# Kernel tuning notes

Hardware: AMD Instinct MI355X
Metric: run time of the kernel (lower is better)

## Reference

```python
"""Hybrid YOCO-style decoder trunk: RG-LRU layers (self-decoder) followed by forgetting-attention layers (cross-decoder).

Inputs:  x (BATCH, SEQ, D_MODEL) float32 residual stream, mem (BATCH, 256, D_MODEL) float32 memory tokens, plus weights.
Output:  (BATCH, SEQ, D_MODEL).
Layers 0..N_A-1 (mixer A): RMSNorm -> one combined projection [lru-x | lru-gate | mem-query] -> causal conv4 + RG-LRU (gelu gated)
  in parallel with 4-head memory cross-attention -> concat -> one output projection -> residual; RMSNorm -> PEER -> residual.
After the last A layer (including its PEER): one shared K / V / forget-gate projection of the stream (QK-normed keys,
  cumulative log forget gates), reused by every B layer.
Layers N_A..DEPTH-1 (mixer B): RMSNorm -> one combined projection [fox-query | mem-query] -> causal forgetting attention
  against the shared K/V in 128-query blocks, in parallel with memory cross-attention -> concat -> one output projection
  -> residual; RMSNorm -> PEER -> residual.
"""
import jax, jax.numpy as jnp
from jax import lax

D_MODEL = 2048
BATCH = 4
SEQ = 4096
DEPTH = 2

HEAD_DIM = 128
MIX_WIDTH = D_MODEL
MEM_WIDTH = D_MODEL // 4
N_MEM_HEADS = MEM_WIDTH // HEAD_DIM
N_MEM = 256
LRU_WIDTH = MIX_WIDTH - MEM_WIDTH
N_LRU_BLOCKS = LRU_WIDTH // HEAD_DIM
FOX_WIDTH = MIX_WIDTH - MEM_WIDTH
N_FOX_HEADS = FOX_WIDTH // HEAD_DIM
CONV_WIDTH = 4
LRU_C = 8.0
BLOCK_Q = 128
PEER_HEADS = 8
N_KEYS = 128
N_EXPERTS = N_KEYS * N_KEYS
PEER_TOPK = 16
D_QUERY = 256
PEER_HALF = D_QUERY // 2
PEER_CHUNK = 128
N_A_LAYERS = (DEPTH + 1) // 2
N_B_LAYERS = DEPTH // 2
RMS_EPS = 1e-6


def rmsnorm(x, g):
    xf = x.astype(jnp.float32)
    y = xf * lax.rsqrt(jnp.mean(xf * xf, axis=-1, keepdims=True) + RMS_EPS)
    return (y * g.astype(jnp.float32)).astype(x.dtype)


def causal_conv(x, w, b):
    c = x.shape[-1]
    y = lax.conv_general_dilated(x, w[:, None, :], window_strides=(1,), padding=((CONV_WIDTH - 1, 0),),
                                 dimension_numbers=('NWC', 'WIO', 'NWC'), feature_group_count=c)
    return y + b


def rg_lru(x, gate_w, gate_b, lam):
    b_, s_, c_ = x.shape
    xb = x.reshape(b_, s_, N_LRU_BLOCKS, HEAD_DIM)
    gates = (jnp.einsum('bsnc,ncg->bsng', xb, gate_w) + gate_b).astype(jnp.float32)
    r = jax.nn.sigmoid(gates[..., :HEAD_DIM]).reshape(b_, s_, c_)
    i = jax.nn.sigmoid(gates[..., HEAD_DIM:]).reshape(b_, s_, c_)
    log_a = -LRU_C * r * jax.nn.softplus(-lam.astype(jnp.float32))
    a = jnp.exp(log_a)
    u = jnp.sqrt(-jnp.expm1(2.0 * log_a)) * (i * x.astype(jnp.float32))

    def combine(left, right):
        a1, b1 = left
        a2, b2 = right
        return a1 * a2, a2 * b1 + b2

    _, h = lax.associative_scan(combine, (a, u), axis=1)
    return h.astype(x.dtype)


def mem_attention(qm, mem_n, w_kv, q_g, k_g):
    b_, s_, _ = qm.shape
    kv = mem_n @ w_kv
    k = rmsnorm(kv[..., :MEM_WIDTH].reshape(b_, N_MEM, N_MEM_HEADS, HEAD_DIM), k_g)
    v = kv[..., MEM_WIDTH:].reshape(b_, N_MEM, N_MEM_HEADS, HEAD_DIM)
    q = rmsnorm(qm.reshape(b_, s_, N_MEM_HEADS, HEAD_DIM), q_g)
    s = jnp.einsum('bshd,bmhd->bhsm', q, k).astype(jnp.float32) * (HEAD_DIM ** -0.5)
    p = jax.nn.softmax(s, axis=-1)
    o = jnp.einsum('bhsm,bmhd->bshd', p.astype(v.dtype), v)
    return o.reshape(b_, s_, MEM_WIDTH)


def shared_kv(x, norm_g, w_kvf, b_f, k_g):
    b_, s_, _ = x.shape
    z = rmsnorm(x, norm_g) @ w_kvf
    k = rmsnorm(z[..., :FOX_WIDTH].reshape(b_, s_, N_FOX_HEADS, HEAD_DIM), k_g)
    v = z[..., FOX_WIDTH:2 * FOX_WIDTH].reshape(b_, s_, N_FOX_HEADS, HEAD_DIM)
    log_f = jax.nn.log_sigmoid((z[..., 2 * FOX_WIDTH:] + b_f).astype(jnp.float32))
    c = jnp.cumsum(log_f, axis=1).transpose(0, 2, 1)
    return k, v, c


def forgetting_attention(q, k, v, c):
    b_, s_, h_, d_ = q.shape
    n_blocks = s_ // BLOCK_Q
    qb = q.reshape(b_, n_blocks, BLOCK_Q, h_, d_).transpose(1, 0, 2, 3, 4)
    cb = c.reshape(b_, h_, n_blocks, BLOCK_Q).transpose(2, 0, 1, 3)
    key_pos = jnp.arange(s_)

    def one_block(args):
        qi, ci, blk = args
        s = jnp.einsum('bqhd,bkhd->bhqk', qi, k).astype(jnp.float32) * (HEAD_DIM ** -0.5)
        s = s + ci[..., :, None] - c[:, :, None, :]
        q_pos = blk * BLOCK_Q + jnp.arange(BLOCK_Q)
        mask = key_pos[None, :] <= q_pos[:, None]
        s = jnp.where(mask, s, -jnp.inf)
        p = jax.nn.softmax(s, axis=-1)
        return jnp.einsum('bhqk,bkhd->bqhd', p.astype(v.dtype), v)

    out = lax.map(one_block, (qb, cb, jnp.arange(n_blocks)))
    return out.transpose(1, 0, 2, 3, 4).reshape(b_, s_, h_ * d_)


def peer(h, w_q, subkeys, u, v):
    b_, s_, d_ = h.shape
    t_ = b_ * s_
    hf = h.reshape(t_, d_)
    q = (hf @ w_q).reshape(t_, PEER_HEADS, 2, PEER_HALF)
    scores = jnp.einsum('thpc,hpkc->thpk', q, subkeys).astype(jnp.float32)
    top_s, top_i = lax.top_k(scores, PEER_TOPK)
    cand_s = top_s[:, :, 0, :, None] + top_s[:, :, 1, None, :]
    cand_i = top_i[:, :, 0, :, None] * N_KEYS + top_i[:, :, 1, None, :]
    best_s, best_j = lax.top_k(cand_s.reshape(t_, PEER_HEADS, PEER_TOPK * PEER_TOPK), PEER_TOPK)
    idx = jnp.take_along_axis(cand_i.reshape(t_, PEER_HEADS, PEER_TOPK * PEER_TOPK), best_j, axis=-1)
    g = jax.nn.softmax(best_s, axis=-1).astype(h.dtype)
    n_sel = PEER_HEADS * PEER_TOPK
    n_chunks = t_ // PEER_CHUNK

    def one_chunk(args):
        xc, ic, gc = args
        act = jax.nn.gelu(jnp.einsum('ced,cd->ce', u[ic], xc))
        return jnp.einsum('ce,ced->cd', gc * act, v[ic])

    out = lax.map(one_chunk, (hf.reshape(n_chunks, PEER_CHUNK, d_),
                              idx.reshape(n_chunks, PEER_CHUNK, n_sel),
                              g.reshape(n_chunks, PEER_CHUNK, n_sel)))
    return out.reshape(b_, s_, d_)


def setup_inputs(seed: int = 0) -> dict:
    key = jax.random.key(seed)
    ks = jax.random.split(key, 32)
    f32 = jnp.float32
    nrm = lambda k, shape, scale: jax.random.normal(k, shape, f32) * scale
    gain = lambda k, shape: 1.0 + 0.02 * jax.random.normal(k, shape, f32)
    a0 = jax.random.uniform(ks[8], (N_A_LAYERS, LRU_WIDTH), f32, 0.9, 0.999) ** (1.0 / LRU_C)
    return {
        "x": nrm(ks[0], (BATCH, SEQ, D_MODEL), 1.0),
        "mem": nrm(ks[1], (BATCH, N_MEM, D_MODEL), 1.0),
        "a_norm_g": gain(ks[2], (N_A_LAYERS, D_MODEL)),
        "a_w_in": nrm(ks[3], (N_A_LAYERS, D_MODEL, 2 * LRU_WIDTH + MEM_WIDTH), D_MODEL ** -0.5),
        "a_conv_w": nrm(ks[4], (N_A_LAYERS, CONV_WIDTH, LRU_WIDTH), CONV_WIDTH ** -0.5),
        "a_conv_b": nrm(ks[5], (N_A_LAYERS, LRU_WIDTH), 0.02),
        "a_gate_w": nrm(ks[6], (N_A_LAYERS, N_LRU_BLOCKS, HEAD_DIM, 2 * HEAD_DIM), HEAD_DIM ** -0.5),
        "a_gate_b": nrm(ks[7], (N_A_LAYERS, N_LRU_BLOCKS, 2 * HEAD_DIM), 0.02),
        "a_lambda": jnp.log(a0) - jnp.log1p(-a0),
        "a_w_out": nrm(ks[9], (N_A_LAYERS, MIX_WIDTH, D_MODEL), MIX_WIDTH ** -0.5),
        "s_norm_g": gain(ks[10], (D_MODEL,)),
        "s_w_kvf": nrm(ks[11], (D_MODEL, 2 * FOX_WIDTH + N_FOX_HEADS), D_MODEL ** -0.5),
        "s_b_f": 2.0 + 0.5 * jax.random.normal(ks[12], (N_FOX_HEADS,), f32),
        "s_k_norm_g": gain(ks[13], (HEAD_DIM,)),
        "b_norm_g": gain(ks[14], (N_B_LAYERS, D_MODEL)),
        "b_w_in": nrm(ks[15], (N_B_LAYERS, D_MODEL, FOX_WIDTH + MEM_WIDTH), D_MODEL ** -0.5),
        "b_q_norm_g": gain(ks[16], (N_B_LAYERS, HEAD_DIM)),
        "b_w_out": nrm(ks[17], (N_B_LAYERS, MIX_WIDTH, D_MODEL), MIX_WIDTH ** -0.5),
        "m_norm_g": gain(ks[18], (DEPTH, D_MODEL)),
        "m_w_kv": nrm(ks[19], (DEPTH, D_MODEL, 2 * MEM_WIDTH), D_MODEL ** -0.5),
        "m_q_norm_g": gain(ks[20], (DEPTH, HEAD_DIM)),
        "m_k_norm_g": gain(ks[21], (DEPTH, HEAD_DIM)),
        "p_norm_g": gain(ks[22], (DEPTH, D_MODEL)),
        "p_w_q": nrm(ks[23], (DEPTH, D_MODEL, PEER_HEADS * D_QUERY), D_MODEL ** -0.5),
        "p_subkeys": nrm(ks[24], (DEPTH, PEER_HEADS, 2, N_KEYS, PEER_HALF), PEER_HALF ** -0.5),
        "p_u": nrm(ks[25], (DEPTH, N_EXPERTS, D_MODEL), D_MODEL ** -0.5),
        "p_v": nrm(ks[26], (DEPTH, N_EXPERTS, D_MODEL), (PEER_HEADS * PEER_TOPK) ** -0.5),
    }


def reference(x, mem, a_norm_g, a_w_in, a_conv_w, a_conv_b, a_gate_w, a_gate_b, a_lambda, a_w_out,
              s_norm_g, s_w_kvf, s_b_f, s_k_norm_g, b_norm_g, b_w_in, b_q_norm_g, b_w_out,
              m_norm_g, m_w_kv, m_q_norm_g, m_k_norm_g, p_norm_g, p_w_q, p_subkeys, p_u, p_v):
    b_, s_, _ = x.shape
    k_sh = v_sh = c_sh = None
    for layer in range(DEPTH):
        mem_n = rmsnorm(mem, m_norm_g[layer])
        if layer < N_A_LAYERS:
            i = layer
            z = rmsnorm(x, a_norm_g[i]) @ a_w_in[i]
            xb = causal_conv(z[..., :LRU_WIDTH], a_conv_w[i], a_conv_b[i])
            yb = z[..., LRU_WIDTH:2 * LRU_WIDTH]
            qm = z[..., 2 * LRU_WIDTH:]
            main = rg_lru(xb, a_gate_w[i], a_gate_b[i], a_lambda[i]) * jax.nn.gelu(yb)
            w_out = a_w_out[i]
        else:
            if layer == N_A_LAYERS:
                k_sh, v_sh, c_sh = shared_kv(x, s_norm_g, s_w_kvf, s_b_f, s_k_norm_g)
            j = layer - N_A_LAYERS
            z = rmsnorm(x, b_norm_g[j]) @ b_w_in[j]
            q = rmsnorm(z[..., :FOX_WIDTH].reshape(b_, s_, N_FOX_HEADS, HEAD_DIM), b_q_norm_g[j])
            qm = z[..., FOX_WIDTH:]
            main = forgetting_attention(q, k_sh, v_sh, c_sh)
            w_out = b_w_out[j]
        mo = mem_attention(qm, mem_n, m_w_kv[layer], m_q_norm_g[layer], m_k_norm_g[layer])
        x = x + jnp.concatenate([main, mo], axis=-1) @ w_out
        x = x + peer(rmsnorm(x, p_norm_g[layer]), p_w_q[layer], p_subkeys[layer], p_u[layer], p_v[layer])
    return x
```

## Files before the change

### kernel.hip

```cpp
#include <hip/hip_runtime.h>
#include <hip/hip_cooperative_groups.h>
#include <cstdio>
#include <cstdint>
namespace cg = cooperative_groups;

#define LAS __attribute__((address_space(3)))
#define GAS __attribute__((address_space(1)))
typedef unsigned short bf16_t;
typedef short bf16x8 __attribute__((ext_vector_type(8)));
typedef short s16x4 __attribute__((ext_vector_type(4)));
typedef float f32x4 __attribute__((ext_vector_type(4)));
typedef float f32x2 __attribute__((ext_vector_type(2)));
typedef float f32x16 __attribute__((ext_vector_type(16)));
typedef unsigned u32x4 __attribute__((ext_vector_type(4)));
typedef unsigned u32x2 __attribute__((ext_vector_type(2)));
typedef _Float16 h2 __attribute__((ext_vector_type(2)));

constexpr int NB = 4, SEQ = 4096, T = NB * SEQ, DM = 2048, LRU = 1536, MEMW = 512, NMEM = 256, NH = 12, HD = 128;
constexpr int NIN0 = 3584, NL1 = 5120, NEXP = 16384, NMROW = NB * NMEM;
constexpr float EPS = 1e-6f;
constexpr int NTHREADS = 512, NWAVES = 8;

constexpr size_t MiB = 1u << 20;
constexpr size_t O_CTL = 0;
// ... 225 lines not shown
        } else if (mode == EM_MKV) {
#pragma unroll
            for (int ai = 0; ai < 2; ++ai)
#pragma unroll
                for (int m = 0; m < 4; ++m) { const int row = row0 + ai * 128 + m * 16;
#pragma unroll
                    for (int bj = 0; bj < 2; ++bj) { const f32x4 v0 = acc[ai][bj][m][0], v1 = acc[ai][bj][m][1];
                        st8(o16 + (size_t)row * NL1 + u.pn * 256 + bj * 128 + cin, v0, v1);
                        if (u.pn < 2) { float s = sq8(v0, v1); s = xsum16(s); s = xsum32(s);
                            if (fq == 0) ssq[(size_t)row * 112 + (u.pn * 2 + bj) * 4 + wc] = s; } } }
        } else if (mode == EM_GATE) {
            const int ch = u.pn * 128 + cin;
            const GAS bf16_t* xc = (const GAS bf16_t*)(ws + O_XC); GAS _Float16* LA = (GAS _Float16*)(ws + O_AA); GAS _Float16* UH = (GAS _Float16*)(ws + O_UU);
            const GAS float* spl = (const GAS float*)(ws + O_SPL) + ch; const GAS float* gb = gate_b + u.pn * 256 + cin;
#pragma unroll
            for (int n = 0; n < 2; ++n) {
                const f32x4 sp = *(const GAS f32x4*)(spl + 4 * n), br = *(const GAS f32x4*)(gb + 4 * n), bi = *(const GAS f32x4*)(gb + 128 + 4 * n);
#pragma unroll
                for (int ai = 0; ai < 2; ++ai)
#pragma unroll
                    for (int m = 0; m < 4; ++m) { const int row = row0 + ai * 128 + m * 16;
                        const u32x2 xw = *(const GAS u32x2*)(xc + (size_t)row * LRU + ch + 4 * n);
                        const f32x4 xv = {bf_lo(xw.x), bf_hi(xw.x), bf_lo(xw.y), bf_hi(xw.y)};
                        float lav[4], uvv[4];
#pragma unroll
                        for (int j = 0; j < 4; ++j) { const float r = sigmoidf_(acc[ai][0][m][n][j] + br[j]), ig = sigmoidf_(acc[ai][1][m][n][j] + bi[j]);
                            const float la = -8.f * r * sp[j];
                            lav[j] = la; uvv[j] = __builtin_amdgcn_sqrtf(one_minus_exp(2.f * la)) * (ig * xv[j]); }
                        { const h2 l0 = {(_Float16)lav[0], (_Float16)lav[1]}, l1 = {(_Float16)lav[2], (_Float16)lav[3]}, u0 = {(_Float16)uvv[0], (_Float16)uvv[1]}, u1 = {(_Float16)uvv[2], (_Float16)uvv[3]};
                          *(GAS u32x2*)(LA + (size_t)row * LRU + ch + 4 * n) = (u32x2){__builtin_bit_cast(unsigned, l0), __builtin_bit_cast(unsigned, l1)};
                          *(GAS u32x2*)(UH + (size_t)row * LRU + ch + 4 * n) = (u32x2){__builtin_bit_cast(unsigned, u0), __builtin_bit_cast(unsigned, u1)}; } }
            }
        } else if (mode == EM_RES) {
            GAS bf16_t* xs = (GAS bf16_t*)(ws + O_XS16); GAS float* rowss = (GAS float*)(ws + O_ROWSS);
#pragma unroll
            for (int ai = 0; ai < 2; ++ai)
#pragma unroll
                for (int m = 0; m < 4; ++m) { const int row = row0 + ai * 128 + m * 16; float s = 0.f;
#pragma unroll
                    for (int bj = 0; bj < 2; ++bj) { const size_t off = (size_t)row * DM + u.pn * 256 + bj * 128 + cin;
                        f32x4 r0, r1;
                        if (resid) { r0 = *(const GAS f32x4*)(resid + off); r1 = *(const GAS f32x4*)(resid + off + 4); }
                        else { const u32x4 w = *(const GAS u32x4*)(xs + off); r0 = (f32x4){bf_lo(w.x), bf_hi(w.x), bf_lo(w.y), bf_hi(w.y)}; r1 = (f32x4){bf_lo(w.z), bf_hi(w.z), bf_lo(w.w), bf_hi(w.w)}; }
                        const f32x4 v0 = acc[ai][bj][m][0] + r0, v1 = acc[ai][bj][m][1] + r1;
                        st8(xs + off, v0, v1); s += sq8(v0, v1); }
                    s = xsum16(s); s = xsum32(s);
                    if (fq == 0) rowss[(size_t)row * 32 + u.pn * 4 + wc] = s; }
        } else if (mode == EM_PQ) {
            const GAS float* rowss = (const GAS float*)(ws + O_ROWSS);
#pragma unroll
            for (int ai = 0; ai < 2; ++ai)
#pragma unroll
                for (int m = 0; m < 4; ++m) { const int row = row0 + ai * 128 + m * 16;
                    const f32x4 p0 = *(const GAS f32x4*)(rowss + (size_t)row * 32 + fq * 8), p1 = *(const GAS f32x4*)(rowss + (size_t)row * 32 + fq * 8 + 4);
                    float s = (p0[0] + p0[1]) + (p0[2] + p0[3]) + (p1[0] + p1[1]) + (p1[2] + p1[3]); s = xsum16(s); s = xsum32(s);
                    const float r = rsqrtf(s * (1.f / DM) + EPS);
#pragma unroll
                    for (int bj = 0; bj < 2; ++bj) st8(o16 + (size_t)row * DM + u.pn * 256 + bj * 128 + cin, acc[ai][bj][m][0] * r, acc[ai][bj][m][1] * r); }
        } else {
            const GAS float* rsp = (const GAS float*)(ws + O_RSP); GAS bf16_t* zl1 = (GAS bf16_t*)(ws + O_ZL1); GAS float* ssl1 = (GAS float*)(ws + O_SSL1);
            const int slot0 = u.pn < 6 ? u.pn * 2 : (u.pn >= 12 ? 12 + (u.pn - 12) * 2 : -1);
#pragma unroll
            for (int ai = 0; ai < 2; ++ai)
#pragma unroll
                for (int m = 0; m < 4; ++m) { const int row = row0 + ai * 128 + m * 16;
                    const f32x4 q0 = *(const GAS f32x4*)(rsp + (size_t)row * 8), q1 = *(const GAS f32x4*)(rsp + (size_t)row * 8 + 4);
                    const float r = rsqrtf(((q0[0] + q0[1]) + (q0[2] + q0[3]) + (q1[0] + q1[1]) + (q1[2] + q1[3])) * (1.f / DM) + EPS);
#pragma unroll
                    for (int bj = 0; bj < 2; ++bj) { const f32x4 v0 = acc[ai][bj][m][0] * r, v1 = acc[ai][bj][m][1] * r;
                        st8(zl1 + (size_t)row * NL1 + u.pn * 256 + bj * 128 + cin, v0, v1);
                        if (slot0 >= 0) { float s = sq8(v0, v1); s = xsum16(s); s = xsum32(s);
                            if (fq == 0) ssl1[(size_t)row * 112 + (slot0 + bj) * 4 + wc] = s; } } }
        }
    }
};

namespace att {
constexpr float SCALE = 0.08838834764831845f;
// ... 25 lines not shown
    }
}
constexpr float THR = 8.f;
__device__ __forceinline__ void partialSM(f32x16& p0, f32x16& p1, float& m_reg, float& mn, float& alpha) {
    float pmax = p0[0]; for (int r = 1; r < 16; ++r) pmax = fmaxf(pmax, p0[r]); for (int r = 0; r < 16; ++r) pmax = fmaxf(pmax, p1[r]);
    { auto rr = __builtin_amdgcn_permlane32_swap(__float_as_uint(pmax), __float_as_uint(pmax), false, false);
      pmax = fmaxf(__uint_as_float(rr[0]), __uint_as_float(rr[1])); }
    constexpr float C2 = 1.4426950408889634f * SCALE;
    if (__builtin_expect(__all((pmax - m_reg) * SCALE <= THR), 1)) { mn = m_reg; alpha = 1.f; }
    else { mn = fmaxf(m_reg, pmax); alpha = __builtin_amdgcn_exp2f((m_reg - mn) * C2); m_reg = mn; }
    const float mnL = -mn * C2;
    for (int r = 0; r < 16; ++r) p0[r] = fmaf(p0[r], C2, mnL); for (int r = 0; r < 16; ++r) p1[r] = fmaf(p1[r], C2, mnL);
    for (int r = 0; r < 16; ++r) p0[r] = __builtin_amdgcn_exp2f(p0[r]);
}
__device__ __forceinline__ void finishSM(f32x16& p0, f32x16& p1, float alpha, float& l_reg, bf16x8& pa0, bf16x8& pa1, bf16x8& pa2, bf16x8& pa3) {
    for (int r = 0; r < 16; ++r) p1[r] = __builtin_amdgcn_exp2f(p1[r]);
    float ps = 0; for (int r = 0; r < 16; ++r) ps += p0[r]; for (int r = 0; r < 16; ++r) ps += p1[r];
    { auto rr = __builtin_amdgcn_permlane32_swap(__float_as_uint(ps), __float_as_uint(ps), false, false);
      ps = __uint_as_float(rr[0]) + __uint_as_float(rr[1]); }
    l_reg = l_reg * alpha + ps;
#define PK4(P, B_, OUT) do { unsigned a0 = cvtpk(P[B_+0], P[B_+1]), a1 = cvtpk(P[B_+2], P[B_+3]);                          \
        unsigned b0 = cvtpk(P[B_+4], P[B_+5]), b1 = cvtpk(P[B_+6], P[B_+7]);                                             \
        auto r0 = __builtin_amdgcn_permlane32_swap(a0, b0, false, false); auto r1 = __builtin_amdgcn_permlane32_swap(a1, b1, false, false); \
        u32x4 w = {r0[0], r1[0], r0[1], r1[1]}; OUT = *reinterpret_cast<bf16x8*>(&w); } while (0)
    PK4(p0, 0, pa0); PK4(p0, 8, pa1); PK4(p1, 0, pa2); PK4(p1, 8, pa3);
#undef PK4
}
template <int KB>
__device__ __forceinline__ void qkt(f32x16& p0, f32x16& p1, const char* K_lds, int r32, int hi, const bf16x8* qr, const float* bp  ) {
    { const f32x4 a = *(const f32x4*)(bp), b = *(const f32x4*)(bp + 8), c = *(const f32x4*)(bp + 16), d = *(const f32x4*)(bp + 24);
      p0 = (f32x16){a[0], a[1], a[2], a[3], b[0], b[1], b[2], b[3], c[0], c[1], c[2], c[3], d[0], d[1], d[2], d[3]}; }
    { const f32x4 a = *(const f32x4*)(bp + 32), b = *(const f32x4*)(bp + 40), c = *(const f32x4*)(bp + 48), d = *(const f32x4*)(bp + 56);
      p1 = (f32x16){a[0], a[1], a[2], a[3], b[0], b[1], b[2], b[3], c[0], c[1], c[2], c[3], d[0], d[1], d[2], d[3]}; }
    const char* kb[4];
#pragma unroll
    for (int dd = 0; dd < 4; ++dd) kb[dd] = K_lds + KB * SHM_K + KSWZ(r32, (dd * 16 + hi * 8) * 2);
#pragma unroll
    for (int d0 = 0; d0 < 8; ++d0) { const char* a = kb[d0 & 3] + (d0 >> 2) * 128;
        bf16x8 b0 = *reinterpret_cast<const bf16x8*>(a);
        bf16x8 b1 = *reinterpret_cast<const bf16x8*>(a + 32 * 256);
        p0 = __builtin_amdgcn_mfma_f32_32x32x16_bf16(b0, qr[d0], p0, 0, 0, 0);
        p1 = __builtin_amdgcn_mfma_f32_32x32x16_bf16(b1, qr[d0], p1, 0, 0, 0); }
}
template <int VB>
__device__ __forceinline__ void pv_tile(f32x16* o, int vb0, bf16x8 pa0, bf16x8 pa1, bf16x8 pa2, bf16x8 pa3) {
#define TRRD(dst, off) asm volatile("ds_read_b64_tr_b16 %0, %1 offset:%2" : "=&v"(dst) : "v"(vb0), "i"(off) : "memory")
#define PV_D0(d0) do { s16x4 l0, l1, l2, l3, h0, h1, h2_, h3; constexpr int b_ = VB * SHM_V + v_rd_off(d0, 0, 0); \
        TRRD(l0, b_); TRRD(h0, b_ + 2048); TRRD(l1, b_ + 4096); TRRD(h1, b_ + 6144); TRRD(l2, b_ + 8192); TRRD(h2_, b_ + 10240); TRRD(l3, b_ + 12288); TRRD(h3, b_ + 14336); \
        asm volatile("s_waitcnt lgkmcnt(0)" ::: "memory"); SBAR();   \
        o[d0] = __builtin_amdgcn_mfma_f32_32x32x16_bf16(pa0, (bf16x8){l0[0], l0[1], l0[2], l0[3], h0[0], h0[1], h0[2], h0[3]}, o[d0], 0, 0, 0);   \
        o[d0] = __builtin_amdgcn_mfma_f32_32x32x16_bf16(pa1, (bf16x8){l1[0], l1[1], l1[2], l1[3], h1[0], h1[1], h1[2], h1[3]}, o[d0], 0, 0, 0);   \
        o[d0] = __builtin_amdgcn_mfma_f32_32x32x16_bf16(pa2, (bf16x8){l2[0], l2[1], l2[2], l2[3], h2_[0], h2_[1], h2_[2], h2_[3]}, o[d0], 0, 0, 0);   \
        o[d0] = __builtin_amdgcn_mfma_f32_32x32x16_bf16(pa3, (bf16x8){l3[0], l3[1], l3[2], l3[3], h3[0], h3[1], h3[2], h3[3]}, o[d0], 0, 0, 0); } while (0)
    PV_D0(0); PV_D0(1); PV_D0(2); PV_D0(3);
#undef PV_D0
#undef TRRD
}

struct BlockRef { const GAS bf16_t* Q; const GAS bf16_t* K; const GAS bf16_t* V; GAS bf16_t* O; const GAS float* qss; const GAS float* kss; const GAS float* cc; const GAS float* gg;
                  int P0, skv; };
constexpr int LDQ = 5120, LDK = 5120, LDO = 2048, LDSS = 112;
struct Seam { bf16x8 qr[8]; bf16x8 st_v0, st_v1, st_k0, st_k1; int jlo; };
#define ROWK(p, k0, rr) ((p) + (size_t)((k0) + (rr)) * LDK + sc)
#define VMW() asm volatile("s_waitcnt vmcnt(0)" ::: "memory")
#define VMWN(n) asm volatile("s_waitcnt vmcnt(%0)" :: "i"(n) : "memory")
#define SLOAD_H(Kp, Vp, k0) do { S.st_v0 = load8(ROWK(Vp, k0, sr)); S.st_v1 = load8(ROWK(Vp, k0, 32 + sr));              \
// ... 65 lines not shown
        finishSM(PY0, PY1, alY, l_reg, pa0, pa1, pa2, pa3); SBAR();                                                           \
        if ((t) + 1 < NT) { SLOAD_H(Kh, Vh, KBASE((t) + 1)); SBAR(); }                                               \
        pv_tile<VB>(o, vb0, pa0, pa1, pa2, pa3); MASKT(PX0, PX1, (t)); partialSM(PX0, PX1, m_reg, mnX, alX);                                        \
        __syncthreads();                                                                                                      \
        if ((t) + 1 < NT) { VMW(); SWRITE_H(SB, KBASE((t) + 1)); }                                                                          \
        RESC(alX); __syncthreads(); } while (0)
    for (int t = 1; t + 1 < NT; t += 2) {
        HALF_STEP(pB0, pB1, mnB, alB, pA0, pA1, alA, t, 1, 0, 0);
        HALF_STEP(pA0, pA1, mnA, alA, pB0, pB1, alB, t + 1, 0, 1, 1);
    }
    const bool even = (NT & 1) == 0;
    if (even) { SBAR(); qkt<1>(pB0, pB1, K_lds, r32, hi, S.qr, bs_l + KBASE(NT - 1)); SBAR(); }
    finishSM(pA0, pA1, alA, l_reg, pa0, pa1, pa2, pa3); SBAR();
    pv_tile<0>(o, vb0, pa0, pa1, pa2, pa3);
    if (even) { MASKT(pB0, pB1, NT - 1); partialSM(pB0, pB1, m_reg, mnB, alB); __syncthreads(); RESC(alB);
        finishSM(pB0, pB1, alB, l_reg, pa0, pa1, pa2, pa3); SBAR(); pv_tile<1>(o, vb0, pa0, pa1, pa2, pa3); }
    SBAR();
    if (hi == 0) li_l[r32] = l_reg; asm volatile("s_waitcnt lgkmcnt(0)" ::: "memory");
    float rli[16];
#pragma unroll
    for (int r = 0; r < 16; ++r) rli[r] = __builtin_amdgcn_rcpf(li_l[crow(r, hi)]);
    GAS bf16_t* Ow = cur.O + (size_t)(wid * QBLK) * LDO;
#pragma unroll
    for (int r = 0; r < 16; ++r) { const int orow = crow(r, hi);
#pragma unroll
        for (int d0 = 0; d0 < 4; ++d0) { const float v = o[d0][r] * rli[r];
            const float vn = dppf<0xB1>(v);
            if ((r32 & 1) == 0) *(GAS unsigned*)(Ow + (size_t)orow * LDO + d0 * 32 + r32) = cvtpk(v, vn); } }
    __syncthreads();
#undef RESC
#undef KBASE
#undef MASKT
#undef HALF_STEP
}
#undef ROWK
#undef VMW
#undef VMWN
#undef SLOAD_H
#undef SWRITE_HK
#undef SWRITE_HV
#undef SWRITE_H
#undef KSWZ
#undef SBAR
}


struct Frame {
    GAS unsigned char* ws; const float* const* in_; GAS float* out;
    __device__ __forceinline__ const GAS float* in(int i) const { return (const GAS float*)in_[i]; }
    int tid, lane, wave, gw, ngw, gtid, ngt;
};
enum { I_X = 0, I_MEM, I_ANORM, I_AWIN, I_ACONVW, I_ACONVB, I_AGATEW, I_AGATEB, I_ALAMBDA, I_AWOUT, I_SNORM, I_SWKVF, I_SBF, I_SKNORM, I_BNORM, I_BWIN, I_BQNORM, I_BWOUT,
       I_MNORM, I_MWKV, I_MQNORM, I_MKNORM, I_PNORM, I_PWQ, I_PSUBK, I_PU, I_PV, N_IN };

struct TrItem { const GAS float* W; const GAS float* gain; GAS bf16_t* WT; int ldw, ldt, row_off, k0, n0; };
__device__ __forceinline__ void tr_load(const TrItem& d, float (&wv)[32], int lane) {
#pragma unroll
    for (int i = 0; i < 32; ++i) wv[i] = __builtin_nontemporal_load(d.W + (size_t)(d.k0 + 2 * i + (lane >> 5)) * d.ldw + d.n0 + (lane & 31));
}
__device__ __forceinline__ void tr_proc(const TrItem& d, float (&wv)[32], LAS float* scr, int lane) {
    if (d.gain) {
#pragma unroll
        for (int i = 0; i < 32; ++i) wv[i] *= d.gain[d.k0 + 2 * i + (lane >> 5)]; }
#pragma unroll
    for (int i = 0; i < 32; ++i) scr[(2 * i + (lane >> 5)) * 33 + (lane & 31)] = wv[i];
    asm volatile("s_waitcnt lgkmcnt(0)" ::: "memory");
// ... 306 lines not shown
#define H2F(us) ((float)__builtin_bit_cast(_Float16, (unsigned short)(us)))
__device__ __forceinline__ float sum8(float v) { v += dppf<0xB1>(v); v += dppf<0x4E>(v); v += dppf<0x141>(v); return v; }
__device__ __forceinline__ void step_xplanes(Frame& F) {
    const GAS bf16_t* xs = (const GAS bf16_t*)(F.ws + O_XS16); GAS unsigned char* x4 = F.ws + O_X4; GAS float* sx = (GAS float*)(F.ws + O_SX);
    const int tlast = F.gw + ((T - 1 - F.gw) / F.ngw) * F.ngw;
#define XP_LOAD(W, t_) do { const int tt_ = (t_) <= tlast ? (t_) : tlast; _Pragma("unroll") for (int c = 0; c < 4; ++c) W[c] = *(const GAS u32x4*)(xs + (size_t)tt_ * DM + F.lane * 32 + 8 * c); } while (0)
    u32x4 w[4], wn[4];
    XP_LOAD(w, F.gw);
    for (int t = F.gw; t < T; t += F.ngw) {
        XP_LOAD(wn, t + F.ngw);
        float xv[32]; float amax = 0.f;
#pragma unroll
        for (int c = 0; c < 4; ++c)
#pragma unroll
            for (int k = 0; k < 4; ++k) { xv[8 * c + 2 * k] = bf_lo(w[c][k]); xv[8 * c + 2 * k + 1] = bf_hi(w[c][k]); amax = fmaxf(amax, fmaxf(fabsf(xv[8 * c + 2 * k]), fabsf(xv[8 * c + 2 * k + 1]))); }
        amax = fmaxf(amax, dppf<0xB1>(amax)); amax = fmaxf(amax, dppf<0x4E>(amax)); amax = fmaxf(amax, dppf<0x141>(amax));
        const float sc = fmaxf(amax, 1e-20f) * (1.f / 119.f), qs = 1.f / sc;
        u32x4 hp, lp;
#pragma unroll
        for (int d = 0; d < 4; ++d) { unsigned hw = 0u, lw = 0u;
#pragma unroll
            for (int k = 0; k < 8; ++k) { const int q = (int)rintf(xv[8 * d + k] * qs); const int h = (q + 8) >> 4, l = q - 16 * h; hw |= (unsigned)(h & 15) << (4 * k); lw |= (unsigned)(l & 15) << (4 * k); }
            hp[d] = hw; lp[d] = lw; }
        *(GAS u32x4*)(x4 + ((size_t)t * 64 + F.lane) * 32) = hp; *(GAS u32x4*)(x4 + ((size_t)t * 64 + F.lane) * 32 + 16) = lp;
        if ((F.lane & 7) == 0) sx[(size_t)t * 8 + (F.lane >> 3)] = sc;
#pragma unroll
        for (int c = 0; c < 4; ++c) w[c] = wn[c];
    }
#undef XP_LOAD
}
__device__ __forceinline__ void step_upass(Frame& F, int layer, int G) {
    const int s = blockIdx.x & 7, wk = (blockIdx.x >> 3) * NWAVES + F.wave, nwk = (G >> 3) * NWAVES;
    const GAS unsigned char* UN = F.ws + O_TAB + (size_t)(layer * 2) * TAB_ONE + (size_t)s * NEXP * 128;
    const GAS int* IDX = (const GAS int*)(F.ws + O_IDX); const GAS unsigned char* x4 = F.ws + O_X4 + s * 256; const GAS float* sxp = (const GAS float*)(F.ws + O_SX) + s;
    GAS _Float16* part = (GAS _Float16*)(F.ws + O_PART) + (size_t)s * T * 128;
    unsigned lo = (unsigned)F.lane; asm volatile("" : "+v"(lo));
    const unsigned j = lo >> 3, p = lo & 7;
    const int tlast = wk + ((T - 1 - wk) / nwk) * nwk;
#define U_LOADID(ID, t_, q_) do { const int tt_ = (t_) <= tlast ? (t_) : tlast; _Pragma("unroll") for (int b = 0; b < 4; ++b) ID[b] = IDX[(size_t)tt_ * 128 + (q_) * 32 + 8 * b + j]; } while (0)
#define U_LOADX(t_) do { const int tt_ = (t_) <= tlast ? (t_) : tlast; xhn = *(const GAS u32x4*)(x4 + (size_t)tt_ * 2048 + p * 32); xln = *(const GAS u32x4*)(x4 + (size_t)tt_ * 2048 + p * 32 + 16); sxn = sxp[(size_t)tt_ * 8]; } while (0)
#define U_ISSUE(UB, ID) do { _Pragma("unroll") for (int b = 0; b < 4; ++b) UB[b] = *(const GAS u32x4*)(UN + (unsigned)(ID[b] * 128 + (int)p * 16)); } while (0)
#define U_QUARTER(UB, vout, q_) do { _Pragma("unroll") for (int b = 0; b < 4; ++b) { int ah = 0, al = 0; \
            ah = __builtin_amdgcn_sdot8((int)UB[b].x, (int)xh.x, ah, false); al = __builtin_amdgcn_sdot8((int)UB[b].x, (int)xl.x, al, false); \
            ah = __builtin_amdgcn_sdot8((int)UB[b].y, (int)xh.y, ah, false); al = __builtin_amdgcn_sdot8((int)UB[b].y, (int)xl.y, al, false); \
            ah = __builtin_amdgcn_sdot8((int)UB[b].z, (int)xh.z, ah, false); al = __builtin_amdgcn_sdot8((int)UB[b].z, (int)xl.z, al, false); \
            ah = __builtin_amdgcn_sdot8((int)UB[b].w, (int)xh.w, ah, false); al = __builtin_amdgcn_sdot8((int)UB[b].w, (int)xl.w, al, false); \
            const float d = sum8((float)(16 * ah + al)) * sxc; vout = (p == (unsigned)(4 * ((q_) & 1) + b)) ? d : vout; } } while (0)
    int idA[4], idB[4]; u32x4 u0[4], u1[4], u2[4], u3[4]; u32x4 xh, xl, xhn, xln; float sxc, sxn;
    U_LOADID(idA, wk, 0); U_LOADID(idB, wk, 1); U_LOADX(wk);
    U_ISSUE(u0, idA); U_LOADID(idA, wk, 2);
    U_ISSUE(u1, idB); U_LOADID(idB, wk, 3);
    U_ISSUE(u2, idA); U_LOADID(idA, wk + nwk, 0);
    xh = xhn; xl = xln; sxc = sxn;
    for (int t = wk; t < T; t += nwk) {
        float v0 = 0.f, v1 = 0.f;
        U_ISSUE(u3, idB); U_LOADID(idB, t + nwk, 1); U_LOADX(t + nwk);
        U_QUARTER(u0, v0, 0);
        U_ISSUE(u0, idA); U_LOADID(idA, t + nwk, 2);
        U_QUARTER(u1, v0, 1);
        U_ISSUE(u1, idB); U_LOADID(idB, t + nwk, 3);
        U_QUARTER(u2, v1, 2);
        U_ISSUE(u2, idA); U_LOADID(idA, t + 2 * nwk, 0);
        U_QUARTER(u3, v1, 3);
        part[(size_t)t * 128 + 8 * p + j] = (_Float16)v0; part[(size_t)t * 128 + 64 + 8 * p + j] = (_Float16)v1;
        xh = xhn; xl = xln; sxc = sxn;
    }
#undef U_LOADID
#undef U_LOADX
#undef U_ISSUE
#undef U_QUARTER
}
__device__ __forceinline__ void step_peer_reduce(Frame& F, int layer) {
    const GAS _Float16* part = (const GAS _Float16*)(F.ws + O_PART); const GAS float* GW = (const GAS float*)(F.ws + O_GW); const GAS int* IDX = (const GAS int*)(F.ws + O_IDX);
    const GAS float* rowss = (const GAS float*)(F.ws + O_ROWSS); GAS unsigned* PK = (GAS unsigned*)(F.ws + O_PK);
    const GAS unsigned char* SU = F.ws + O_TAB + (size_t)(layer * 2) * TAB_ONE + TAB_NIB; const GAS unsigned char* SV = SU + TAB_ONE;
    constexpr int NIT = T * 2;
    struct SA { int id; float gw, rs; float p[8]; }; struct SB { u32x4 su, sv; };
#define RA(X, it_) do { const int ii_ = (it_) < NIT ? (it_) : NIT - 1; const size_t i_ = (size_t)ii_ * 64 + F.lane; X.id = IDX[i_]; X.gw = GW[i_]; X.rs = rowss[(size_t)(ii_ >> 1) * 32 + (F.lane & 31)]; \
        _Pragma("unroll") for (int s = 0; s < 8; ++s) X.p[s] = (float)part[(size_t)s * T * 128 + i_]; } while (0)
#define RB(Y, X) do { Y.su = *(const GAS u32x4*)(SU + (size_t)X.id * 16); Y.sv = *(const GAS u32x4*)(SV + (size_t)X.id * 16); } while (0)
// ... 218 lines not shown
            case ST_G_OUT1: g = {(const GAS bf16_t*)(ws + O_CAT), (const GAS bf16_t*)(ws + O_WOUT1), T, DM, DM, DM, DM, 0}; E.mode = EM_RES; E.resid = nullptr; break;
            default:        g = {(const GAS bf16_t*)(ws + O_XS16), (const GAS bf16_t*)(ws + O_WQ1), T, DM, DM, DM, DM, 0}; E.mode = EM_PQ; E.o16 = (GAS bf16_t*)(ws + O_Q16); break;
            }
            pg8::StaticOrder S; S.init(g.M, g.N, G, (int)((blockIdx.x + G - shift) % G));
#ifndef DIS_GEMM
            { int tg_; MAKE_TID(tg_);
              pg8::gemm_phase<Epi, false>((LAS unsigned char*)lds, g, S, E, tg_); }
#endif
            if (st == ST_G_MKV1 && blockIdx.x >= 160) { MAKE_FRAME(F); convert_tables(F, 1, 0, CONV1_SPLIT, (blockIdx.x - 160) * NWAVES + F.wave, (G - 160) * NWAVES); }
        } else if ((ATTN_STEPS >> st) & 1u) {
            const int nun = st == ST_A_FOX ? 3 : 1;
            for (int ui = 0; ui < nun; ++ui) {
                att::BlockRef r;
                if (st == ST_A_FOX) {
                    const int i = blockIdx.x, x = i & 15, bh = (i >> 4) + 16 * ui, qb = ui == 0 ? x : (ui == 1 ? 15 - x : ((x * 5 + 3) & 15));
                    const int b = bh / NH, h = bh % NH; const size_t row0 = (size_t)b * SEQ + qb * 256;
                    const GAS bf16_t* z = (const GAS bf16_t*)(ws + O_ZL1);
                    r.Q = z + row0 * NL1 + 3072 + h * 128; r.K = z + (size_t)b * SEQ * NL1 + h * 128; r.V = z + (size_t)b * SEQ * NL1 + 1536 + h * 128;
                    r.O = (GAS bf16_t*)(ws + O_CAT) + row0 * DM + h * 128;
                    const GAS float* ss = (const GAS float*)(ws + O_SSL1);
                    r.qss = ss + row0 * 112 + (12 + h) * 4; r.kss = ss + (size_t)b * SEQ * 112 + h * 4; r.cc = (const GAS float*)(ws + O_CC) + (size_t)bh * SEQ; r.gg = (const GAS float*)(ws + O_GG) + 384;
                    r.P0 = qb * 256; r.skv = SEQ;
                } else {
                    const int l = st == ST_A_MEM0 ? 0 : 1; const int i = blockIdx.x, qblk = i >> 2, h = i & 3, b = qblk >> 4; const size_t row0 = (size_t)qblk * 256;
                    r.Q = (const GAS bf16_t*)(ws + O_ZL1) + row0 * NL1 + 4608 + h * 128; r.qss = (const GAS float*)(ws + O_SSL1) + row0 * 112 + (24 + h) * 4;
                    const GAS bf16_t* kv = (const GAS bf16_t*)(ws + O_MKV) + ((size_t)l * NMROW + b * NMEM) * NL1;
                    r.K = kv + h * 128; r.V = kv + 512 + h * 128; r.kss = (const GAS float*)(ws + O_MKSS) + ((size_t)l * NMROW + b * NMEM) * 112 + h * 4;
                    r.O = (GAS bf16_t*)(ws + O_CAT) + row0 * DM + LRU + h * 128; r.cc = nullptr; r.gg = (const GAS float*)(ws + O_GG) + 128 * (1 + l);
                    r.P0 = SEQ; r.skv = NMEM;
                }
                att::Seam S;
                int tid_u; MAKE_TID(tid_u);
#ifndef DIS_ATTN
                att::attn_prime(r, (char*)lds, S, tid_u);
                att::attn_block(r, (char*)lds, S, tid_u);
#endif
            }
        } else {
            MAKE_FRAME(F);
            switch (st) {
#ifndef DIS_MISC
            case ST_PROLOGUE: step_prologue(F, (LAS unsigned char*)lds); break;
            case ST_CONV: step_conv(F); break;
            case ST_SCAN1: step_scan1(F); break;
            case ST_SCAN2: step_scan2(F); break;
#endif
#ifndef DIS_TOPK
            case ST_TOPK0: step_topk(F, (LAS unsigned char*)lds, 0); step_xplanes(F); break;
            case ST_TOPK1: step_topk(F, (LAS unsigned char*)lds, 1); step_xplanes(F); break;
#endif
#ifndef DIS_GATHER
            case ST_UPASS0: step_upass(F, 0, G); break;
            case ST_UPASS1: step_upass(F, 1, G); break;
            case ST_PRED0: step_peer_reduce(F, 0); break;
            case ST_PRED1: step_peer_reduce(F, 1); break;
            case ST_VPASS0: step_vpass(F, 0, G, rep + 1 < nrep); break;
            case ST_VPASS1: step_vpass(F, 1, G, rep + 1 < nrep); break;
#endif
#ifndef DIS_MISC
            case ST_CPREFIX: step_cprefix(F, (LAS unsigned char*)lds); convert_tables(F, 1, G > 160 ? CONV1_SPLIT : 0, 2 * NEXP, F.gw, F.ngw); break;
#endif
            default: break;
            }
        }
        if (rep + 1 < nrep) xcd_barrier(gbar, wave_s);
      }
        if (((SYNC_AFTER >> st) & 1u) && st + 1 < args.hi) xcd_barrier(gbar, wave_s);
    }
}

#ifndef N_LAUNCH_MODE
#define N_LAUNCH_MODE 1
#endif
extern "C" void kernel_launch(void* const* d_in, const int* in_sizes, int n_in, void* d_out, int out_size, void* d_ws, size_t ws_size, hipStream_t stream) {
    static int grid = 0;
    if (grid == 0) {
        if (n_in != N_IN || in_sizes[0] != T * DM || out_size != T * DM || ws_size < WS_END) {
            fprintf(stderr, "kernel_launch: unexpected shapes (n_in %d, in0 %d, out %d, ws %zu, need %zu)\n", n_in, n_in > 0 ? in_sizes[0] : -1, out_size, ws_size, (size_t)WS_END); grid = -1; return; }
        int dev = 0, cus = 0, per_cu = 0;
        hipGetDevice(&dev); hipDeviceGetAttribute(&cus, hipDeviceAttributeMultiprocessorCount, dev);
        hipFuncSetAttribute((const void*)yoco_fwd, hipFuncAttributeMaxDynamicSharedMemorySize, LDS_BYTES);
        hipOccupancyMaxActiveBlocksPerMultiprocessor(&per_cu, (const void*)yoco_fwd, NTHREADS, LDS_BYTES);
// ... 27 lines not shown
```

Before: 2.820 ms.

## Fuse PEER int4 x-plane quantization into residual epilogue; add dedicated memory-attention path

```diff
diff --git a/kernel.hip b/kernel.hip
--- a/kernel.hip
+++ b/kernel.hip
@@ -281,7 +281,7 @@
                           *(GAS u32x2*)(UH + (size_t)row * LRU + ch + 4 * n) = (u32x2){__builtin_bit_cast(unsigned, u0), __builtin_bit_cast(unsigned, u1)}; } }
             }
         } else if (mode == EM_RES) {
-            GAS bf16_t* xs = (GAS bf16_t*)(ws + O_XS16); GAS float* rowss = (GAS float*)(ws + O_ROWSS);
+            GAS bf16_t* xs = (GAS bf16_t*)(ws + O_XS16); GAS float* rowss = (GAS float*)(ws + O_ROWSS); GAS unsigned char* x4p = ws + O_X4; GAS float* sxa = (GAS float*)(ws + O_SX);
 #pragma unroll
             for (int ai = 0; ai < 2; ++ai)
 #pragma unroll
@@ -292,7 +292,16 @@
                         if (resid) { r0 = *(const GAS f32x4*)(resid + off); r1 = *(const GAS f32x4*)(resid + off + 4); }
                         else { const u32x4 w = *(const GAS u32x4*)(xs + off); r0 = (f32x4){bf_lo(w.x), bf_hi(w.x), bf_lo(w.y), bf_hi(w.y)}; r1 = (f32x4){bf_lo(w.z), bf_hi(w.z), bf_lo(w.w), bf_hi(w.w)}; }
                         const f32x4 v0 = acc[ai][bj][m][0] + r0, v1 = acc[ai][bj][m][1] + r1;
-                        st8(xs + off, v0, v1); s += sq8(v0, v1); }
+                        st8(xs + off, v0, v1); s += sq8(v0, v1);
+                        float am = fmaxf(fmaxf(fmaxf(fabsf(v0[0]), fabsf(v0[1])), fmaxf(fabsf(v0[2]), fabsf(v0[3]))), fmaxf(fmaxf(fabsf(v1[0]), fabsf(v1[1])), fmaxf(fabsf(v1[2]), fabsf(v1[3]))));
+                        am = xmax16(am); am = xmax32(am);
+                        const float sc = fmaxf(am, 1e-20f) * (1.f / 119.f), qs = __builtin_amdgcn_rcpf(sc);
+                        unsigned hw = 0u, lw = 0u;
+#pragma unroll
+                        for (int k = 0; k < 8; ++k) { const int b = __float_as_int(fmaf(k < 4 ? v0[k & 3] : v1[k & 3], qs, 12582912.f));
+                            lw |= (unsigned)(b & 15) << (4 * k); hw |= (unsigned)(((b + 8) >> 4) & 15) << (4 * k); }
+                        *(GAS u32x2*)(x4p + ((size_t)row * 64 + u.pn * 8 + bj * 4 + wc) * 32 + fq * 8) = (u32x2){hw, lw};
+                        if (fq == 0) sxa[(size_t)(u.pn * 8 + bj * 4 + wc) * T + row] = sc; }
                     s = xsum16(s); s = xsum32(s);
                     if (fq == 0) rowss[(size_t)row * 32 + u.pn * 4 + wc] = s; }
         } else if (mode == EM_PQ) {
@@ -384,6 +393,19 @@
       p0 = (f32x16){a[0], a[1], a[2], a[3], b[0], b[1], b[2], b[3], c[0], c[1], c[2], c[3], d[0], d[1], d[2], d[3]}; }
     { const f32x4 a = *(const f32x4*)(bp + 32), b = *(const f32x4*)(bp + 40), c = *(const f32x4*)(bp + 48), d = *(const f32x4*)(bp + 56);
       p1 = (f32x16){a[0], a[1], a[2], a[3], b[0], b[1], b[2], b[3], c[0], c[1], c[2], c[3], d[0], d[1], d[2], d[3]}; }
+    const char* kb[4];
+#pragma unroll
+    for (int dd = 0; dd < 4; ++dd) kb[dd] = K_lds + KB * SHM_K + KSWZ(r32, (dd * 16 + hi * 8) * 2);
+#pragma unroll
+    for (int d0 = 0; d0 < 8; ++d0) { const char* a = kb[d0 & 3] + (d0 >> 2) * 128;
+        bf16x8 b0 = *reinterpret_cast<const bf16x8*>(a);
+        bf16x8 b1 = *reinterpret_cast<const bf16x8*>(a + 32 * 256);
+        p0 = __builtin_amdgcn_mfma_f32_32x32x16_bf16(b0, qr[d0], p0, 0, 0, 0);
+        p1 = __builtin_amdgcn_mfma_f32_32x32x16_bf16(b1, qr[d0], p1, 0, 0, 0); }
+}
+template <int KB>
+__device__ __forceinline__ void qkt0(f32x16& p0, f32x16& p1, const char* K_lds, int r32, int hi, const bf16x8* qr) {
+    p0 = f32x16{}; p1 = f32x16{};
     const char* kb[4];
 #pragma unroll
     for (int dd = 0; dd < 4; ++dd) kb[dd] = K_lds + KB * SHM_K + KSWZ(r32, (dd * 16 + hi * 8) * 2);
@@ -515,6 +537,57 @@
 #undef KBASE
 #undef MASKT
 #undef HALF_STEP
+}
+constexpr int MOFF_K = 4 * SHM_V, MOFF_WS = MOFF_K + 4 * SHM_K, MOFF_KS = MOFF_WS + 2048;
+__device__ __forceinline__ void mem_attn_unit(const BlockRef& cur, char* lds, const int tid) {
+    const int wid = __builtin_amdgcn_readfirstlane(tid >> 6), lane = tid & 63, r32 = lane & 31, hi = lane >> 5;
+    const int sr = tid >> 4, sc = (tid & 15) * 8, kws = KSWZ(sr, sc * 2), vst0 = v_st(sr, sc), vst1 = v_st(32 + sr, sc);
+    char* V_lds = lds; char* K_lds = lds + MOFF_K; float* ks_l = (float*)(lds + MOFF_KS);
+    float* ws = (float*)(lds + MOFF_WS) + wid * 64; float* li_l = ws, * al_l = ws + 32;
+    float ksv = 0.f;
+    if (tid < 256) { const f32x4 p = *(const GAS f32x4*)(cur.kss + (size_t)tid * LDSS); ksv = rsqrtf(((p[0] + p[1]) + (p[2] + p[3])) * (1.f / 128.f) + EPS); }
+    bf16x8 kk[4][2], vv[4][2];
+#pragma unroll
+    for (int t = 0; t < 4; ++t) { kk[t][0] = load8(ROWK(cur.K, t * KVBLK, sr)); kk[t][1] = load8(ROWK(cur.K, t * KVBLK, 32 + sr)); vv[t][0] = load8(ROWK(cur.V, t * KVBLK, sr)); vv[t][1] = load8(ROWK(cur.V, t * KVBLK, 32 + sr)); }
+    const int qrow = wid * QBLK + r32;
+    const f32x4 qp = *(const GAS f32x4*)(cur.qss + (size_t)qrow * LDSS);
+    u32x4 qw[8];
+#pragma unroll
+    for (int d0 = 0; d0 < 8; ++d0) qw[d0] = *(const GAS u32x4*)(cur.Q + (size_t)qrow * LDQ + d0 * 16 + hi * 8);
+    if (tid < 256) ks_l[tid] = ksv;
+    __syncthreads();
+#pragma unroll
+    for (int t = 0; t < 4; ++t) { *(bf16x8*)(K_lds + t * SHM_K + kws) = scale8(kk[t][0], ks_l[t * KVBLK + sr]); *(bf16x8*)(K_lds + t * SHM_K + kws + 32 * 256) = scale8(kk[t][1], ks_l[t * KVBLK + 32 + sr]);
+        *(bf16x8*)(V_lds + t * SHM_V + vst0) = vv[t][0]; *(bf16x8*)(V_lds + t * SHM_V + vst1) = vv[t][1]; }
+    const float rq = rsqrtf(((qp[0] + qp[1]) + (qp[2] + qp[3])) * (1.f / 128.f) + EPS);
+    bf16x8 qr[8];
+#pragma unroll
+    for (int d0 = 0; d0 < 8; ++d0) { const u32x4 w = qw[d0];
+        const f32x4 g0 = *(const GAS f32x4*)(cur.gg + d0 * 16 + hi * 8), g1 = *(const GAS f32x4*)(cur.gg + d0 * 16 + hi * 8 + 4);
+        u32x4 o; o.x = cvtpk(bf_lo(w.x) * rq * g0[0], bf_hi(w.x) * rq * g0[1]); o.y = cvtpk(bf_lo(w.y) * rq * g0[2], bf_hi(w.y) * rq * g0[3]);
+        o.z = cvtpk(bf_lo(w.z) * rq * g1[0], bf_hi(w.z) * rq * g1[1]); o.w = cvtpk(bf_lo(w.w) * rq * g1[2], bf_hi(w.w) * rq * g1[3]);
+        qr[d0] = *reinterpret_cast<bf16x8*>(&o); }
+    __syncthreads();
+    const int vb0 = (int)(uintptr_t)V_lds + v_rd_base(lane);
+    float m_reg = -1e30f, l_reg = 0; f32x16 o[4] = {};
+#define MEM_TILE(t) do { f32x16 p0, p1; float mn, al; bf16x8 pa0, pa1, pa2, pa3; \
+        qkt0<t>(p0, p1, K_lds, r32, hi, qr); partialSM(p0, p1, m_reg, mn, al); \
+        if (__any(al < 1.f)) { if (hi == 0) al_l[r32] = al; asm volatile("s_waitcnt lgkmcnt(0)" ::: "memory"); for (int d_ = 0; d_ < 4; ++d_) for (int r = 0; r < 16; ++r) o[d_][r] *= al_l[crow(r, hi)]; } \
+        finishSM(p0, p1, al, l_reg, pa0, pa1, pa2, pa3); SBAR(); pv_tile<t>(o, vb0, pa0, pa1, pa2, pa3); SBAR(); } while (0)
+    MEM_TILE(0); MEM_TILE(1); MEM_TILE(2); MEM_TILE(3);
+#undef MEM_TILE
+    if (hi == 0) li_l[r32] = l_reg; asm volatile("s_waitcnt lgkmcnt(0)" ::: "memory");
+    float rli[16];
+#pragma unroll
+    for (int r = 0; r < 16; ++r) rli[r] = __builtin_amdgcn_rcpf(li_l[crow(r, hi)]);
+    GAS bf16_t* Ow = cur.O + (size_t)(wid * QBLK) * LDO;
+#pragma unroll
+    for (int r = 0; r < 16; ++r) { const int orow = crow(r, hi);
+#pragma unroll
+        for (int d0 = 0; d0 < 4; ++d0) { const float v = o[d0][r] * rli[r];
+            const float vn = dppf<0xB1>(v);
+            if ((r32 & 1) == 0) *(GAS unsigned*)(Ow + (size_t)orow * LDO + d0 * 32 + r32) = cvtpk(v, vn); } }
+    __syncthreads();
 }
 #undef ROWK
 #undef VMW
@@ -887,20 +960,20 @@
 __device__ __forceinline__ void step_upass(Frame& F, int layer, int G) {
     const int s = blockIdx.x & 7, wk = (blockIdx.x >> 3) * NWAVES + F.wave, nwk = (G >> 3) * NWAVES;
     const GAS unsigned char* UN = F.ws + O_TAB + (size_t)(layer * 2) * TAB_ONE + (size_t)s * NEXP * 128;
-    const GAS int* IDX = (const GAS int*)(F.ws + O_IDX); const GAS unsigned char* x4 = F.ws + O_X4 + s * 256; const GAS float* sxp = (const GAS float*)(F.ws + O_SX) + s;
+    const GAS int* IDX = (const GAS int*)(F.ws + O_IDX); const GAS unsigned char* x4 = F.ws + O_X4 + s * 256; const GAS float* sxp = (const GAS float*)(F.ws + O_SX) + (size_t)s * 8 * T;
     GAS _Float16* part = (GAS _Float16*)(F.ws + O_PART) + (size_t)s * T * 128;
     unsigned lo = (unsigned)F.lane; asm volatile("" : "+v"(lo));
     const unsigned j = lo >> 3, p = lo & 7;
     const int tlast = wk + ((T - 1 - wk) / nwk) * nwk;
 #define U_LOADID(ID, t_, q_) do { const int tt_ = (t_) <= tlast ? (t_) : tlast; _Pragma("unroll") for (int b = 0; b < 4; ++b) ID[b] = IDX[(size_t)tt_ * 128 + (q_) * 32 + 8 * b + j]; } while (0)
-#define U_LOADX(t_) do { const int tt_ = (t_) <= tlast ? (t_) : tlast; xhn = *(const GAS u32x4*)(x4 + (size_t)tt_ * 2048 + p * 32); xln = *(const GAS u32x4*)(x4 + (size_t)tt_ * 2048 + p * 32 + 16); sxn = sxp[(size_t)tt_ * 8]; } while (0)
+#define U_LOADX(t_) do { const int tt_ = (t_) <= tlast ? (t_) : tlast; xhn = *(const GAS u32x4*)(x4 + (size_t)tt_ * 2048 + p * 32); xln = *(const GAS u32x4*)(x4 + (size_t)tt_ * 2048 + p * 32 + 16); sxn = sxp[(size_t)p * T + tt_]; } while (0)
 #define U_ISSUE(UB, ID) do { _Pragma("unroll") for (int b = 0; b < 4; ++b) UB[b] = *(const GAS u32x4*)(UN + (unsigned)(ID[b] * 128 + (int)p * 16)); } while (0)
 #define U_QUARTER(UB, vout, q_) do { _Pragma("unroll") for (int b = 0; b < 4; ++b) { int ah = 0, al = 0; \
-            ah = __builtin_amdgcn_sdot8((int)UB[b].x, (int)xh.x, ah, false); al = __builtin_amdgcn_sdot8((int)UB[b].x, (int)xl.x, al, false); \
-            ah = __builtin_amdgcn_sdot8((int)UB[b].y, (int)xh.y, ah, false); al = __builtin_amdgcn_sdot8((int)UB[b].y, (int)xl.y, al, false); \
-            ah = __builtin_amdgcn_sdot8((int)UB[b].z, (int)xh.z, ah, false); al = __builtin_amdgcn_sdot8((int)UB[b].z, (int)xl.z, al, false); \
-            ah = __builtin_amdgcn_sdot8((int)UB[b].w, (int)xh.w, ah, false); al = __builtin_amdgcn_sdot8((int)UB[b].w, (int)xl.w, al, false); \
-            const float d = sum8((float)(16 * ah + al)) * sxc; vout = (p == (unsigned)(4 * ((q_) & 1) + b)) ? d : vout; } } while (0)
+            ah = __builtin_amdgcn_sdot8((int)UB[b].x, (int)xh.x, ah, false); al = __builtin_amdgcn_sdot8((int)UB[b].x, (int)xh.y, al, false); \
+            ah = __builtin_amdgcn_sdot8((int)UB[b].y, (int)xh.z, ah, false); al = __builtin_amdgcn_sdot8((int)UB[b].y, (int)xh.w, al, false); \
+            ah = __builtin_amdgcn_sdot8((int)UB[b].z, (int)xl.x, ah, false); al = __builtin_amdgcn_sdot8((int)UB[b].z, (int)xl.y, al, false); \
+            ah = __builtin_amdgcn_sdot8((int)UB[b].w, (int)xl.z, ah, false); al = __builtin_amdgcn_sdot8((int)UB[b].w, (int)xl.w, al, false); \
+            const float d = sum8((float)(16 * ah + al) * sxc); vout = (p == (unsigned)(4 * ((q_) & 1) + b)) ? d : vout; } } while (0)
     int idA[4], idB[4]; u32x4 u0[4], u1[4], u2[4], u3[4]; u32x4 xh, xl, xhn, xln; float sxc, sxn;
     U_LOADID(idA, wk, 0); U_LOADID(idB, wk, 1); U_LOADX(wk);
     U_ISSUE(u0, idA); U_LOADID(idA, wk, 2);
@@ -1185,8 +1258,8 @@
                 att::Seam S;
                 int tid_u; MAKE_TID(tid_u);
 #ifndef DIS_ATTN
-                att::attn_prime(r, (char*)lds, S, tid_u);
-                att::attn_block(r, (char*)lds, S, tid_u);
+                if (st == ST_A_FOX) { att::attn_prime(r, (char*)lds, S, tid_u); att::attn_block(r, (char*)lds, S, tid_u); }
+                else att::mem_attn_unit(r, (char*)lds, tid_u);
 #endif
             }
         } else {
@@ -1199,8 +1272,8 @@
             case ST_SCAN2: step_scan2(F); break;
 #endif
 #ifndef DIS_TOPK
-            case ST_TOPK0: step_topk(F, (LAS unsigned char*)lds, 0); step_xplanes(F); break;
-            case ST_TOPK1: step_topk(F, (LAS unsigned char*)lds, 1); step_xplanes(F); break;
+            case ST_TOPK0: step_topk(F, (LAS unsigned char*)lds, 0); break;
+            case ST_TOPK1: step_topk(F, (LAS unsigned char*)lds, 1); break;
 #endif
 #ifndef DIS_GATHER
             case ST_UPASS0: step_upass(F, 0, G); break;
```

New measurement: 2.793 ms. About the same (-0.9%).
